# Kernel tuning notes

Measured on AMD Instinct MI355X. Metric: run time of the kernel, lower is better.

## Reference

```python
import jax
import jax.numpy as jnp
from jax import lax

D_MODEL = 2048
BATCH = 4
SEQ = 2048
DEPTH = 4

GRID_W = 64
CTX_LEN = 256
N_MIXERS = 3
EXPAND = 2
D_INNER = EXPAND * D_MODEL
HEAD_DIM = 128
N_HEADS = D_INNER // HEAD_DIM
WIN_H = 8
WIN_W = 16
RPB_H = 2 * WIN_H - 1
RPB_W = 2 * WIN_W - 1
POOL_SIZES = (2, 4, 8, 16)
N_POOL_GROUPS = len(POOL_SIZES)
POOL_GROUP = D_INNER // N_POOL_GROUPS
HGRN_HEADS = D_INNER // HEAD_DIM
HGRN_KDIM = 128
FORGET_DIM = HGRN_HEADS * HGRN_KDIM
CHUNK = 32
N_NA = (DEPTH + 2) // 3
N_POOL = (DEPTH + 1) // 3
N_HGRN = DEPTH // 3
EPS = 1e-6
MOD_STD = 0.5


def rmsnorm(x, g):
    xf = x.astype(jnp.float32)
    y = xf * lax.rsqrt(jnp.mean(xf * xf, axis=-1, keepdims=True) + EPS)
    return (y * g.astype(jnp.float32)).astype(x.dtype)


def _heads(t):
    b, n, _ = t.shape
    return t.reshape(b, n, -1, HEAD_DIM).transpose(0, 2, 1, 3)


def na_mixer(h, hc, w_in, rpb, w_out, need_ctx):
    B, T, _ = h.shape
    rows = T // GRID_W
    wh = min(WIN_H, rows)
    q, k, v, z = jnp.split(h @ w_in, 4, axis=-1)
    qc, kc, vc, zc = jnp.split(hc @ w_in, 4, axis=-1)
    sc = HEAD_DIM ** -0.5
    grid = (B, N_HEADS, rows, GRID_W, HEAD_DIM)
    qg = (_heads(q) * sc).reshape(grid)
    kg = _heads(k).reshape(grid)
    vg = _heads(v).reshape(grid)
    kch, vch = _heads(kc), _heads(vc)
    col = jnp.arange(GRID_W)
    c0 = jnp.clip(col - WIN_W // 2, 0, GRID_W - WIN_W)
    dcol = col[None, :] - col[:, None]
    col_in = (col[None, :] >= c0[:, None]) & (col[None, :] < c0[:, None] + WIN_W)
    rpb_c = rpb[:, :, jnp.clip(dcol, -(WIN_W - 1), WIN_W - 1) + (WIN_W - 1)]
    n_lat = wh * GRID_W

    def row_block(args):
        r, q_r = args
        r0 = jnp.clip(r - wh // 2, 0, rows - wh)
        k_b = lax.dynamic_slice_in_dim(kg, r0, wh, axis=2)
        v_b = lax.dynamic_slice_in_dim(vg, r0, wh, axis=2)
        drow = r0 + jnp.arange(wh) - r + (WIN_H - 1)
        bias = jnp.take(rpb_c, drow, axis=1).transpose(0, 2, 1, 3)
        s_lat = jnp.einsum('bhqd,bhrkd->bhqrk', q_r, k_b).astype(jnp.float32) + bias.astype(jnp.float32)
        s_lat = jnp.where(col_in[:, None, :], s_lat, -jnp.inf).reshape(B, N_HEADS, GRID_W, n_lat)
        s_ctx = jnp.einsum('bhqd,bhmd->bhqm', q_r, kch).astype(jnp.float32)
        p = jax.nn.softmax(jnp.concatenate([s_lat, s_ctx], axis=-1), axis=-1).astype(v_b.dtype)
        p_lat = p[..., :n_lat].reshape(B, N_HEADS, GRID_W, wh, GRID_W)
        return (jnp.einsum('bhqrk,bhrkd->bhqd', p_lat, v_b)
                + jnp.einsum('bhqm,bhmd->bhqd', p[..., n_lat:], vch))

    o = lax.map(row_block, (jnp.arange(rows), qg.transpose(2, 0, 1, 3, 4)))
    o = o.transpose(1, 0, 3, 2, 4).reshape(B, T, D_INNER)
    y = (o * jax.nn.silu(z)) @ w_out
    yc = None
    if need_ctx:
        qch = _heads(qc) * sc
        pc = jax.nn.softmax(jnp.einsum('bhqd,bhkd->bhqk', qch, kch).astype(jnp.float32), axis=-1)
        oc = jnp.einsum('bhqk,bhkd->bhqd', pc.astype(vch.dtype), vch)
        oc = oc.transpose(0, 2, 1, 3).reshape(B, -1, D_INNER)
        yc = (oc * jax.nn.silu(zc)) @ w_out
    return y, yc


def centred_mean(u, w):
    T = u.shape[1]
    cs = jnp.cumsum(u.astype(jnp.float32), axis=1)
    cs = jnp.pad(cs, ((0, 0), (1, 0), (0, 0)))
    t = jnp.arange(T)
    lo = jnp.clip(t - w // 2, 0, T)
    hi = jnp.clip(t + w - w // 2, 0, T)
    cnt = (hi - lo).astype(jnp.float32)
    return ((cs[:, hi] - cs[:, lo]) / cnt[None, :, None]).astype(u.dtype)


def _pool_branch(t, w_in, w_grp, scale, w_out):
    u, z = jnp.split(t @ w_in, 2, axis=-1)
    ug = u.reshape(u.shape[0], u.shape[1], N_POOL_GROUPS, POOL_GROUP)
    pooled = jnp.stack([centred_mean(ug[:, :, g, :], POOL_SIZES[g]) for g in range(N_POOL_GROUPS)], axis=2) - ug
    y = jnp.einsum('btgc,gce->btge', pooled, w_grp).reshape(u.shape) * scale
    return (y * jax.nn.silu(z)) @ w_out


def pool_mixer(h, hc, w_in, w_grp, scale, w_out, need_ctx):
    y = _pool_branch(h, w_in, w_grp, scale, w_out)
    yc = _pool_branch(hc, w_in, w_grp, scale, w_out) if need_ctx else None
    return y, yc


def hgrn_scan(q, k, v, logf, s0):
    B, H, N, _ = q.shape
    dv = v.shape[-1]
    nc = N // CHUNK

    def chunks(t):
        return t.astype(jnp.float32).reshape(B, H, nc, CHUNK, t.shape[-1]).transpose(2, 0, 1, 3, 4)

    lower = jnp.tril(jnp.ones((CHUNK, CHUNK), dtype=bool))[:, :, None]

    def step(S, inp):
        qc, kc, vc, lf = inp
        b = jnp.cumsum(lf, axis=2)
        diff = b[:, :, :, None, :] - b[:, :, None, :, :]
        decay = jnp.exp(jnp.where(lower, diff, -jnp.inf))
        att = jnp.einsum('bhtsk,bhsk->bhts', qc[:, :, :, None, :] * decay, kc)
        o = jnp.einsum('bhts,bhsv->bhtv', att, vc) + jnp.einsum('bhtk,bhkv->bhtv', qc * jnp.exp(b), S)
        b_end = b[:, :, -1:, :]
        S = (jnp.exp(b_end[:, :, 0, :])[..., None] * S
             + jnp.einsum('bhsk,bhsv->bhkv', kc * jnp.exp(b_end - b), vc))
        return S, o

    S, o = lax.scan(step, s0, (chunks(q), chunks(k), chunks(v), chunks(logf)))
    return o.transpose(1, 2, 0, 3, 4).reshape(B, H, N, dv), S


def _hgrn_project(t, w_in, lb):
    Bn, N, _ = t.shape
    F = FORGET_DIM
    q, a_f, a_b, v, z = jnp.split(t @ w_in, [F, 2 * F, 3 * F, 3 * F + D_INNER], axis=-1)

    def hd(a, d):
        return a.reshape(Bn, N, HGRN_HEADS, d).transpose(0, 2, 1, 3)

    f_f = lb[0] + (1.0 - lb[0]) * jax.nn.sigmoid(a_f.astype(jnp.float32))
    f_b = lb[1] + (1.0 - lb[1]) * jax.nn.sigmoid(a_b.astype(jnp.float32))
    return (hd(jax.nn.silu(q), HGRN_KDIM), hd(1.0 - f_f, HGRN_KDIM), hd(jnp.log(f_f), HGRN_KDIM),
            hd(1.0 - f_b, HGRN_KDIM), hd(jnp.log(f_b), HGRN_KDIM), hd(v, HEAD_DIM), z)


def _hgrn_out(o, z, g, w_out):
    B, H, N, dv = o.shape
    o = o.transpose(0, 2, 1, 3)
    o = o * lax.rsqrt(jnp.mean(o * o, axis=-1, keepdims=True) + EPS)
    o = (o.reshape(B, N, H * dv) * g.astype(jnp.float32)).astype(z.dtype)
    return (o * jax.nn.silu(z)) @ w_out


def hgrn_mixer(h, hc, layer, w_in, lb_raw, g_norm, w_out, need_ctx):
    probs = jax.nn.softmax(lb_raw.astype(jnp.float32), axis=1)
    lb = (jnp.cumsum(probs, axis=1) - probs[:, :1])[:, layer]
    q, kf, lff, kb, lfb, v, z = _hgrn_project(h, w_in, lb)
    qc, kfc, lffc, kbc, lfbc, vc, zc = _hgrn_project(hc, w_in, lb)
    s0 = jnp.zeros((h.shape[0], HGRN_HEADS, HGRN_KDIM, HEAD_DIM), jnp.float32)

    def flip(t):
        return jnp.flip(t, axis=2)

    oc_f, s_f = hgrn_scan(qc, kfc, vc, lffc, s0)
    oc_b, s_b = hgrn_scan(flip(qc), flip(kbc), flip(vc), flip(lfbc), s0)
    o_f, _ = hgrn_scan(q, kf, v, lff, s_f)
    o_b, _ = hgrn_scan(flip(q), flip(kb), flip(v), flip(lfb), s_b)
    y = _hgrn_out(o_f + flip(o_b), z, g_norm, w_out)
    yc = _hgrn_out(oc_f + flip(oc_b), zc, g_norm, w_out) if need_ctx else None
    return y, yc


def setup_inputs(seed: int = 0) -> dict:
    key = jax.random.key(seed)
    ks = jax.random.split(key, 20)
    f32 = jnp.float32

    def nrm(k, shape, s):
        return jax.random.normal(k, shape, f32) * s

    return {
        'x': nrm(ks[0], (BATCH, SEQ, D_MODEL), 1.0),
        'c': nrm(ks[1], (BATCH, D_MODEL), 1.0),
        'ctx': nrm(ks[2], (BATCH, CTX_LEN, D_MODEL), 1.0),
        'c_ctx': nrm(ks[3], (D_MODEL,), 1.0),
        'w_mod': nrm(ks[4], (DEPTH, D_MODEL, 3 * D_MODEL), MOD_STD * D_MODEL ** -0.5),
        'b_mod': nrm(ks[5], (DEPTH, 3 * D_MODEL), 0.02),
        'g_pre': 1.0 + nrm(ks[6], (DEPTH, D_MODEL), 0.02),
        'g_post': 1.0 + nrm(ks[7], (DEPTH, D_MODEL), 0.02),
        'na_w_in': nrm(ks[8], (N_NA, D_MODEL, 4 * D_INNER), D_MODEL ** -0.5),
        'na_rpb': nrm(ks[9], (N_NA, N_HEADS, RPB_H, RPB_W), 0.1),
        'na_w_out': nrm(ks[10], (N_NA, D_INNER, D_MODEL), D_INNER ** -0.5),
        'pool_w_in': nrm(ks[11], (N_POOL, D_MODEL, 2 * D_INNER), D_MODEL ** -0.5),
        'pool_w_grp': nrm(ks[12], (N_POOL, N_POOL_GROUPS, POOL_GROUP, POOL_GROUP), POOL_GROUP ** -0.5),
        'pool_scale': 1.0 + nrm(ks[13], (N_POOL, D_INNER), 0.02),
        'pool_w_out': nrm(ks[14], (N_POOL, D_INNER, D_MODEL), D_INNER ** -0.5),
        'hgrn_w_in': nrm(ks[15], (N_HGRN, D_MODEL, 3 * FORGET_DIM + 2 * D_INNER), D_MODEL ** -0.5),
        'hgrn_lb': nrm(ks[16], (2, DEPTH, FORGET_DIM), 0.1),
        'hgrn_gnorm': 1.0 + nrm(ks[17], (N_HGRN, D_INNER), 0.02),
        'hgrn_w_out': nrm(ks[18], (N_HGRN, D_INNER, D_MODEL), D_INNER ** -0.5),
    }


def reference(x, c, ctx, c_ctx, w_mod, b_mod, g_pre, g_post, na_w_in, na_rpb, na_w_out,
              pool_w_in, pool_w_grp, pool_scale, pool_w_out, hgrn_w_in, hgrn_lb, hgrn_gnorm, hgrn_w_out):
    xc = ctx
    for i in range(DEPTH):
        kind, j = i % N_MIXERS, i // N_MIXERS
        need_ctx = i < DEPTH - 1
        mod = jax.nn.silu(c) @ w_mod[i] + b_mod[i]
        shift, scale, gate = jnp.split(mod[:, None, :], 3, axis=-1)
        modc = jax.nn.silu(c_ctx) @ w_mod[i] + b_mod[i]
        shift_c, scale_c, gate_c = jnp.split(modc, 3, axis=-1)
        h = rmsnorm(x, g_pre[i]) * (1.0 + scale) + shift
        hc = rmsnorm(xc, g_pre[i]) * (1.0 + scale_c) + shift_c
        if kind == 0:
            y, yc = na_mixer(h, hc, na_w_in[j], na_rpb[j], na_w_out[j], need_ctx)
        elif kind == 1:
            y, yc = pool_mixer(h, hc, pool_w_in[j], pool_w_grp[j], pool_scale[j], pool_w_out[j], need_ctx)
        else:
            y, yc = hgrn_mixer(h, hc, i, hgrn_w_in[j], hgrn_lb, hgrn_gnorm[j], hgrn_w_out[j], need_ctx)
        x = x + gate * rmsnorm(y, g_post[i])
        if need_ctx:
            xc = xc + gate_c * rmsnorm(yc, g_post[i])
    return x
```

## Files before the change

### kernel.hip

```cpp
#ifndef DBG_NL
#define DBG_NL 4
#endif
#include <hip/hip_runtime.h>
#include <hip/hip_cooperative_groups.h>
#include <cstdio>
#include <cstdint>
namespace cg = cooperative_groups;

#define LAS __attribute__((address_space(3)))
#define GAS __attribute__((address_space(1)))
typedef unsigned short bf16_t;
typedef short bf16x8 __attribute__((ext_vector_type(8)));
typedef float f32x4 __attribute__((ext_vector_type(4)));
typedef unsigned u32x4 __attribute__((ext_vector_type(4)));
typedef unsigned u32x2 __attribute__((ext_vector_type(2)));

constexpr int DM = 2048, NB = 4, SEQ = 2048, CTX = 256, DI = 4096;
constexpr int MLAT = NB * SEQ, MCTX = NB * CTX, MTOT = MLAT + MCTX;
constexpr float EPS = 1e-6f;
constexpr int NTHR = 512, NWAVES = 8;
constexpr int LDS_BYTES = 147456;

constexpr size_t MiB = 1u << 20;
constexpr size_t WS_MOD = 1 * MiB;
// ... 174 lines not shown
__device__ __forceinline__ const char* unit_a(const LAS unsigned char* jt, const Unit& u, size_t tstep) {
    const LAS unsigned char* jp = jt + u.job * 128;
    return (const char*)jl_p(jp + 0) + (size_t)(u.pn / jl_i(jp + 24)) * jl_p(jp + 32) * 2 + (size_t)u.pm * tstep;
}
__device__ __forceinline__ const char* unit_b(const LAS unsigned char* jt, const Unit& u, size_t tstep) {
    const LAS unsigned char* jp = jt + u.job * 128;
    return (const char*)jl_p(jp + 8) + (size_t)u.pn * tstep;
}

__device__ __forceinline__ void gemm_phase(LAS unsigned char* lds, const LAS unsigned char* jt, const int K, const int n0, const int n1, const int G, const int c) {
    int tid_ = threadIdx.x; asm volatile("" : "+v"(tid_));
    const int tid = tid_, wid = __builtin_amdgcn_readfirstlane(tid >> 6), lane = tid & 63, wr = wid >> 2, wc = wid & 3, fr = lane & 15, fq = lane >> 4;
    const int nt = K / BK;
    unsigned voffA[2], voffB[2];
#pragma unroll
    for (int i = 0; i < 2; ++i) { int R, C; stage_rc(tid * 16 + i * 8192, R, C); const int Rb = (R & ~31) + perm32(R & 31);
        voffA[i] = (unsigned)(R * K + C) * 2u; voffB[i] = (unsigned)(Rb * K + C) * 2u; }
    const size_t kstep = (size_t)(BK * 2);
    const size_t hstep = (size_t)HALF * K * 2;
    const size_t tstep = 2 * hstep;
    const unsigned ldsw = (unsigned)wid * 1024u;
    const int aoff = lds_byte(wr * 64 + fr, fq * 8), boff = lds_byte(wc * 32 + fr, fq * 8);
#define PG8_SA(b, h) (((b) * 2 + (h)) * HTB)
#define PG8_SB(b, h) ((4 + (b) * 2 + (h)) * HTB)
#define PG8_STAGE(bufoff, gbase, voff) do { _Pragma("unroll") for (int _i = 0; _i < 2; ++_i) \
        __builtin_amdgcn_global_load_lds((const unsigned*)((const char*)(gbase) + (voff)[_i]), (LAS unsigned*)(lds + (bufoff) + ldsw + _i * 8192), 16, 0, 0); } while (0)
#define PG8_LDA(dst, b, h) do { _Pragma("unroll") for (int m = 0; m < 4; ++m) _Pragma("unroll") for (int k = 0; k < 2; ++k) dst[m][k] = *(const LAS bf16x8*)(lds + PG8_SA(b, h) + aoff + m * 2048 + k * 1024); } while (0)
#define PG8_LDB(dst, b, h) do { _Pragma("unroll") for (int n = 0; n < 2; ++n) _Pragma("unroll") for (int k = 0; k < 2; ++k) dst[n][k] = *(const LAS bf16x8*)(lds + PG8_SB(b, h) + boff + n * 2048 + k * 1024); } while (0)
#define PG8_MMA(ai, bj, At, Bt) do { __builtin_amdgcn_s_setprio(1); _Pragma("unroll") for (int m = 0; m < 4; ++m) _Pragma("unroll") for (int n = 0; n < 2; ++n) _Pragma("unroll") for (int k = 0; k < 2; ++k) \
        acc[ai][bj][m][n] = __builtin_amdgcn_mfma_f32_16x16x32_bf16(Bt[n][k], At[m][k], acc[ai][bj][m][n], 0, 0, 0); __builtin_amdgcn_s_setprio(0); } while (0)
#define PG8_WAIT_V(n) asm volatile("s_waitcnt vmcnt(" #n ")" ::: "memory")
#define PG8_WAIT_L(n) asm volatile("s_waitcnt lgkmcnt(" #n ")" ::: "memory")
#define PG8_BAR __builtin_amdgcn_s_barrier()
#define PG8_SCHED __builtin_amdgcn_sched_barrier(0)
#define PG8_UA(u) unit_a(jt, (u), tstep)
#define PG8_UB(u) unit_b(jt, (u), tstep)
    Unit cur, nxt; int ui = 0;
    if (!next_unit(0, G, c, jt, n0, n1, cur)) return;
    f32x4 acc[2][2][4][2];
#pragma unroll
    for (int a = 0; a < 2; ++a)
#pragma unroll
        for (int b = 0; b < 2; ++b)
#pragma unroll
            for (int m = 0; m < 4; ++m)
#pragma unroll
                for (int n = 0; n < 2; ++n) acc[a][b][m][n] = (f32x4){0.f, 0.f, 0.f, 0.f};
    bf16x8 At[4][2], B0[2][2], B1[2][2];
    const char* cA = PG8_UA(cur); const char* cB = PG8_UB(cur);
    PG8_STAGE(PG8_SB(0, 0), cB, voffB); PG8_STAGE(PG8_SB(0, 1), cB + hstep, voffB); PG8_STAGE(PG8_SA(0, 0), cA, voffA); PG8_STAGE(PG8_SA(0, 1), cA + hstep, voffA);
    if (wr == 1) PG8_BAR;
    PG8_WAIT_V(2); PG8_BAR;
    PG8_STAGE(PG8_SB(1, 0), cB + kstep, voffB); PG8_STAGE(PG8_SA(1, 0), cA + kstep, voffA); PG8_STAGE(PG8_SB(1, 1), cB + hstep + kstep, voffB);
    PG8_WAIT_V(6); PG8_BAR;
    for (;;) {
        const bool has_next = next_unit(ui + 1, G, c, jt, n0, n1, nxt);
        const char* nA = cA; const char* nB = cB;
        if (has_next) { nA = PG8_UA(nxt); nB = PG8_UB(nxt); }
        for (int t = 0; t < nt; t += 2) {
            const bool last = (t == nt - 2);
            const char* a1 = cA + (size_t)(t + 1) * kstep;
            const char* a2 = last ? nA : cA + (size_t)(t + 2) * kstep; const char* b2 = last ? nB : cB + (size_t)(t + 2) * kstep;
            const char* a3 = a2 + kstep; const char* b3 = b2 + kstep;
            PG8_LDB(B0, 0, 0); PG8_LDB(B1, 0, 1); PG8_SCHED; PG8_LDA(At, 0, 0); PG8_STAGE(PG8_SA(1, 1), a1 + hstep, voffA);
            PG8_WAIT_V(8); PG8_WAIT_L(0); PG8_BAR; PG8_MMA(0, 0, At, B0); PG8_MMA(0, 1, At, B1); PG8_BAR; PG8_SCHED;
            PG8_LDA(At, 0, 1); PG8_STAGE(PG8_SB(0, 0), b2, voffB); PG8_STAGE(PG8_SB(0, 1), b2 + hstep, voffB); PG8_STAGE(PG8_SA(0, 0), a2, voffA);
            PG8_WAIT_V(8); PG8_WAIT_L(0); PG8_BAR; PG8_MMA(1, 0, At, B0); PG8_MMA(1, 1, At, B1); PG8_BAR; PG8_SCHED;
            PG8_LDB(B0, 1, 0); PG8_LDB(B1, 1, 1); PG8_SCHED; PG8_LDA(At, 1, 0); PG8_STAGE(PG8_SA(0, 1), a2 + hstep, voffA);
            PG8_WAIT_V(8); PG8_WAIT_L(0); PG8_BAR; PG8_MMA(0, 0, At, B0); PG8_MMA(0, 1, At, B1); PG8_BAR; PG8_SCHED;
            PG8_LDA(At, 1, 1); PG8_STAGE(PG8_SB(1, 0), b3, voffB); PG8_STAGE(PG8_SB(1, 1), b3 + hstep, voffB); PG8_STAGE(PG8_SA(1, 0), a3, voffA);
            PG8_WAIT_V(8); PG8_WAIT_L(0); PG8_BAR; PG8_MMA(1, 0, At, B0); PG8_MMA(1, 1, At, B1); PG8_BAR; PG8_SCHED;
        }
        if (wr == 0) PG8_BAR;
        epilogue(acc, jt, cur, wr, wc, fr, fq);
        if (!has_next) break;
#pragma unroll
        for (int a = 0; a < 2; ++a)
#pragma unroll
            for (int b = 0; b < 2; ++b)
#pragma unroll
                for (int m = 0; m < 4; ++m)
#pragma unroll
                    for (int n = 0; n < 2; ++n) acc[a][b][m][n] = (f32x4){0.f, 0.f, 0.f, 0.f};
        cur = nxt; cA = nA; cB = nB; ++ui;
        if (wr == 1) PG8_BAR;
    }
    PG8_WAIT_V(0);
    PG8_BAR;
#undef PG8_SA
#undef PG8_SB
#undef PG8_STAGE
#undef PG8_LDA
#undef PG8_LDB
#undef PG8_MMA
#undef PG8_WAIT_V
#undef PG8_WAIT_L
#undef PG8_BAR
#undef PG8_SCHED
#undef PG8_UA
#undef PG8_UB
}
}

struct Args {
    const float* in[19]; float* out; unsigned char* ws;
};

__device__ __forceinline__ void tr_item(const float* __restrict__ W, int K, int N, bf16_t* WT, int segperm, LAS float* scr, int item, int lane) {
    const int nblk = N >> 6, kb = item / nblk, nb = item - kb * nblk, k0 = kb << 6, n0 = nb << 6;
    const float* src = W + (size_t)k0 * N + n0 + lane;
#pragma unroll 16
    for (int i = 0; i < 64; ++i) scr[i * 65 + lane] = src[(size_t)i * N];
    LDS_WAIT();
    const int seg = n0 >> 12, dseg = (segperm >> (4 * seg)) & 15, drow0 = n0 + (dseg - seg) * 4096;
    const int c = lane & 7;
#pragma unroll
    for (int j = 0; j < 8; ++j) {
        const int n = (lane >> 3) + 8 * j; const LAS float* s = scr + (8 * c) * 65 + n;
        u32x4 o; o.x = pk2(s[0], s[65]); o.y = pk2(s[130], s[195]); o.z = pk2(s[260], s[325]); o.w = pk2(s[390], s[455]);
        *(u32x4*)(WT + (size_t)(drow0 + n) * K + k0 + 8 * c) = o;
    }
    LDS_WAIT();
}

__device__ __forceinline__ void transpose_layer(const Args& a, int layer, LAS unsigned char* lds, int gw, int NGW, int wave, int lane) {
    LAS float* scr = (LAS float*)(lds + wave * 16640);
    bf16_t* WIN = (bf16_t*)(a.ws + WS_WIN); bf16_t* WOUT = (bf16_t*)(a.ws + WS_WOUT); bf16_t* WG = (bf16_t*)(a.ws + WS_WG);
    const int kind = layer % 3, j = layer / 3;
    if (kind == 0) {
        const float* win = a.in[8] + (size_t)j * DM * 16384; const float* wout = a.in[10] + (size_t)j * DI * DM;
        const int n_in = (DM / 64) * (16384 / 64), n_out = (DI / 64) * (DM / 64);
        for (int it = gw; it < n_in + n_out; it += NGW) {
            if (it < n_in) tr_item(win, DM, 16384, WIN, 0x2310, scr, it, lane);
            else tr_item(wout, DI, DM, WOUT, 0x43210, scr, it - n_in, lane);
        }
    } else if (kind == 1) {
        const float* win = a.in[11]; const float* wg = a.in[12]; const float* wout = a.in[14];
        const int n_in = (DM / 64) * (8192 / 64), n_g = 16 * 16, n_out = (DI / 64) * (DM / 64);
        for (int it = gw; it < n_in + 4 * n_g + n_out; it += NGW) {
            if (it < n_in) tr_item(win, DM, 8192, WIN, 0x43210, scr, it, lane);
            else if (it < n_in + 4 * n_g) { const int g = (it - n_in) / n_g, r = (it - n_in) % n_g; tr_item(wg + (size_t)g * 1024 * 1024, 1024, 1024, WG + (size_t)g * 1024 * 1024, 0x43210, scr, r, lane); }
            else tr_item(wout, DI, DM, WOUT, 0x43210, scr, it - n_in - 4 * n_g, lane);
        }
    } else {
        const float* win = a.in[15]; const float* wout = a.in[18];
        const int n_in = (DM / 64) * (20480 / 64), n_out = (DI / 64) * (DM / 64);
        for (int it = gw; it < n_in + n_out; it += NGW) {
            if (it < n_in) tr_item(win, DM, 20480, WIN, 0x34210, scr, it, lane);
            else tr_item(wout, DI, DM, WOUT, 0x43210, scr, it - n_in, lane);
        }
    }
}

__device__ __forceinline__ void row_phase(const Args& a, int li, int gw, int NGW, int lane) {
    const float* MOD = (const float*)(a.ws + WS_MOD);
    float* XC = (float*)(a.ws + WS_XC); bf16_t* H = (bf16_t*)(a.ws + WS_H);
    const bf16_t* Y = (const bf16_t*)(a.ws + WS_S0 + 5 * SLOT);
    const int nrows = (li == 4) ? MLAT : MTOT;
    for (int row = gw; row < nrows; row += NGW) {
        const bool lat = row < MLAT;
        const int mr = lat ? (row >> 11) : 4;
        float* xrow = lat ? a.out + (size_t)row * DM : XC + (size_t)(row - MLAT) * DM;
        f32x4 xv[8];
        if (li == 0) {
            const float* src = lat ? a.in[0] + (size_t)row * DM : a.in[2] + (size_t)(row - MLAT) * DM;
#pragma unroll
            for (int j = 0; j < 8; ++j) xv[j] = *(const f32x4*)(src + 4 * lane + 256 * j);
#pragma unroll
            for (int j = 0; j < 8; ++j) *(f32x4*)(xrow + 4 * lane + 256 * j) = xv[j];
        } else {
            const bool upd = !(li == 4 && !lat);
#pragma unroll
            for (int j = 0; j < 8; ++j) xv[j] = *(const f32x4*)(xrow + 4 * lane + 256 * j);
            if (upd) {
                const bf16_t* yrow = Y + (size_t)row * DM;
                const float* gate = MOD + (size_t)((li - 1) * 5 + mr) * 6144 + 4096;
                const float* gpost = a.in[7] + (size_t)(li - 1) * DM;
                f32x4 yv[8]; float ss = 0.f;
#pragma unroll
                for (int j = 0; j < 8; ++j) { const u32x2 yw = *(const u32x2*)(yrow + 4 * lane + 256 * j); yv[j] = (f32x4){bflo(yw.x), bfhi(yw.x), bflo(yw.y), bfhi(yw.y)}; ss += (yv[j].x * yv[j].x + yv[j].y * yv[j].y) + (yv[j].z * yv[j].z + yv[j].w * yv[j].w); }
                const float rstd = rsqrtf(wave_sum(ss) * (1.0f / DM) + EPS);
#pragma unroll
                for (int j = 0; j < 8; ++j) {
                    const f32x4 g = *(const f32x4*)(gate + 4 * lane + 256 * j), gp = *(const f32x4*)(gpost + 4 * lane + 256 * j);
                    xv[j] += g * (yv[j] * rstd * gp);
                    *(f32x4*)(xrow + 4 * lane + 256 * j) = xv[j];
                }
            }
        }
        if (li < 4) {
            float ss = 0.f;
#pragma unroll
            for (int j = 0; j < 8; ++j) ss += (xv[j].x * xv[j].x + xv[j].y * xv[j].y) + (xv[j].z * xv[j].z + xv[j].w * xv[j].w);
            const float rstd = rsqrtf(wave_sum(ss) * (1.0f / DM) + EPS);
            const float* shift = MOD + (size_t)(li * 5 + mr) * 6144; const float* scale = shift + 2048;
            const float* gpre = a.in[6] + (size_t)li * DM;
            bf16_t* hrow = H + (size_t)row * DM;
#pragma unroll
            for (int j = 0; j < 8; ++j) {
                const f32x4 sh = *(const f32x4*)(shift + 4 * lane + 256 * j), sc = *(const f32x4*)(scale + 4 * lane + 256 * j), gp = *(const f32x4*)(gpre + 4 * lane + 256 * j);
                const f32x4 hv = (xv[j] * rstd * gp) * (1.0f + sc) + sh;
                u32x2 w; w.x = pk2(hv.x, hv.y); w.y = pk2(hv.z, hv.w);
                *(u32x2*)(hrow + 4 * lane + 256 * j) = w;
            }
        }
    }
}

__device__ __forceinline__ void init_phase(const Args& a, LAS unsigned char* lds, int G) {
    LAS float* sc = (LAS float*)lds;
    LAS float* red = sc + 5 * 2048;
    const int tid = my_tid();
    float* MOD = (float*)(a.ws + WS_MOD); float* LB = (float*)(a.ws + WS_LB);
    for (int e = tid; e < 5 * 2048; e += NTHR) { const int r = e >> 11, k = e & 2047; const float v = r < 4 ? a.in[1][r * 2048 + k] : a.in[3][k]; sc[e] = silu_f(v); }
    __syncthreads();
    for (int item = blockIdx.x; item < 384; item += G) {
        const int layer = item / 96, n0 = (item % 96) * 64, ks = tid >> 6, nn = tid & 63;
        float acc0 = 0.f, acc1 = 0.f, acc2 = 0.f, acc3 = 0.f, acc4 = 0.f;
        const float* wp = a.in[4] + ((size_t)layer * 2048 + ks * 256) * 6144 + n0 + nn;
        const LAS float* sp = sc + ks * 256;
#pragma unroll 32
        for (int kk = 0; kk < 256; ++kk) {
            const float w = wp[(size_t)kk * 6144];
            acc0 += sp[kk] * w; acc1 += sp[2048 + kk] * w; acc2 += sp[4096 + kk] * w; acc3 += sp[6144 + kk] * w; acc4 += sp[8192 + kk] * w;
        }
        red[(ks * 5 + 0) * 64 + nn] = acc0; red[(ks * 5 + 1) * 64 + nn] = acc1; red[(ks * 5 + 2) * 64 + nn] = acc2; red[(ks * 5 + 3) * 64 + nn] = acc3; red[(ks * 5 + 4) * 64 + nn] = acc4;
        __syncthreads();
        if (tid < 320) {
            const int r = tid >> 6, n2 = tid & 63; float s = 0.f;
#pragma unroll
            for (int k8 = 0; k8 < 8; ++k8) s += red[(k8 * 5 + r) * 64 + n2];
            MOD[(size_t)(layer * 5 + r) * 6144 + n0 + n2] = s + a.in[5][layer * 6144 + n0 + n2];
        }
        __syncthreads();
    }
    const int gt = blockIdx.x * NTHR + tid;
    if (gt < 2 * 4096) {
        const int d = gt >> 12, f = gt & 4095; const float* p = a.in[16] + (size_t)d * 4 * 4096 + f;
        const float l0 = p[0], l1 = p[4096], l2 = p[8192], l3 = p[12288];
        const float mx = fmaxf(fmaxf(l0, l1), fmaxf(l2, l3));
        const float e0 = expf(l0 - mx), e1 = expf(l1 - mx), e2 = expf(l2 - mx), e3 = expf(l3 - mx);
        LB[gt] = (e1 + e2) / (e0 + e1 + e2 + e3);
    }
}

typedef float f32x16 __attribute__((ext_vector_type(16)));
__device__ __forceinline__ void attn_phase(const Args& a, int layer, LAS unsigned char* lds, int G, int need_ctx) {
    const int tid = my_tid(), wave = __builtin_amdgcn_readfirstlane(tid >> 6), lane = tid & 63, q = lane & 31, hh = lane >> 5;
    const bf16_t* Q = (const bf16_t*)(a.ws + WS_S0); const bf16_t* Kp = (const bf16_t*)(a.ws + WS_S0 + SLOT);
    const bf16_t* SZ = (const bf16_t*)(a.ws + WS_S0 + 2 * SLOT); const bf16_t* Vt = (const bf16_t*)(a.ws + WS_S0 + 3 * SLOT);
    bf16_t* GT = (bf16_t*)(a.ws + WS_S0 + 4 * SLOT);
    const float* rpb = a.in[9] + (size_t)(layer / 3) * 32 * 465;
    LAS float* rp = (LAS float*)(lds + wave * 2048);
    const int gw = blockIdx.x * NWAVES + wave, NGW = G * NWAVES;
    const int nlat = 8192, ntask = nlat + (need_ctx ? 1024 : 0);
    const int sig = (q & 19) | ((q & 8) >> 1) | ((q & 4) << 1);
    for (int task = gw; task < ntask; task += NGW) {
        const bool lat = task < nlat;
        int b, h, r = 0, j = 0, qtok;
        if (lat) { j = task & 3; r = 2 * ((task >> 2) & 15); h = (task >> 6) & 31; b = task >> 11; qtok = b * SEQ + (r + (q >> 4)) * 64 + 16 * j + (q & 15); }
        else { const int t2 = task - nlat; h = (t2 >> 3) & 31; b = t2 >> 8; qtok = MLAT + b * CTX + 32 * (t2 & 7) + q; }
        bf16x8 qf[8];
#pragma unroll
        for (int c = 0; c < 8; ++c) qf[c] = *(const bf16x8*)(Q + (size_t)qtok * DI + h * 128 + 16 * c + 8 * hh);
        if (lat) {
            LDS_WAIT();
            for (int e = lane; e < 465; e += 64) rp[e] = rpb[h * 465 + e];
            LDS_WAIT();
        }
        const int r0a = min(max(r - 4, 0), 24), r0b = min(max(r - 3, 0), 24), nband = lat ? (r0b + 8 - r0a) : 0;
        const int qr = r + (q >> 4), myr0 = (q >> 4) ? r0b : r0a;
        const int cw = min(max(16 * j - 8, 0), 32), qcol = 16 * j + (q & 15), c0 = min(max(qcol - 8, 0), 48);
        const int nst = nband + 8;
        const int kb_lat = b * SEQ + r0a * 64 + cw, kb_ctx = MLAT + b * CTX;
        const bf16_t* kbase = Kp + (size_t)h * 1024 + (size_t)(sig >> 3) * 32768 + (sig & 7) * 16 + 8 * hh;
        const bf16_t* vbase = Vt + (size_t)h * 1024 + (size_t)hh * 32768 + q * 8;
        float m_run = -1e30f, l_run = 0.f;
        f32x16 OT[4];
#pragma unroll
        for (int d = 0; d < 4; ++d)
#pragma unroll
            for (int t = 0; t < 16; ++t) OT[d][t] = 0.f;
        bf16x8 kreg[8], vreg[8];
        { const int kb0 = nband ? kb_lat : kb_ctx;
#pragma unroll
          for (int c = 0; c < 8; ++c) kreg[c] = *(const bf16x8*)(kbase + (size_t)(kb0 >> 3) * 32768 + 128 * c); }
        for (int st = 0; st < nst; ++st) {
            const bool isl = st < nband;
            const int keybase = isl ? kb_lat + st * 64 : kb_ctx + 32 * (st - nband);
#pragma unroll
            for (int d = 0; d < 4; ++d)
#pragma unroll
                for (int s2 = 0; s2 < 2; ++s2) vreg[d * 2 + s2] = *(const bf16x8*)(vbase + (size_t)(keybase >> 3) * 32768 + s2 * 65536 + d * 256);
            f32x16 sc;
#pragma unroll
            for (int t = 0; t < 16; ++t) sc[t] = 0.f;
#pragma unroll
            for (int c = 0; c < 8; ++c) sc = __builtin_amdgcn_mfma_f32_32x32x16_bf16(kreg[c], qf[c], sc, 0, 0, 0);
            if (st + 1 < nst) {
                const int kn = (st + 1 < nband) ? kb_lat + (st + 1) * 64 : kb_ctx + 32 * (st + 1 - nband);
#pragma unroll
                for (int c = 0; c < 8; ++c) kreg[c] = *(const bf16x8*)(kbase + (size_t)(kn >> 3) * 32768 + 128 * c);
            }
            if (isl) {
                const int kr = r0a + st; const bool rowok = (kr >= myr0) && (kr < myr0 + 8);
                const int brow = (kr - qr + 7) * 31 - qcol + 15;
#pragma unroll
                for (int t = 0; t < 16; ++t) {
                    const int kc = cw + 16 * (t >> 3) + 8 * hh + (t & 7); const bool valid = rowok && (kc >= c0) && (kc < c0 + 16);
                    const float bias = rp[valid ? (brow + kc) : 0];
                    sc[t] = valid ? sc[t] + bias : -3.0e38f;
                }
            }
            float mx = sc[0];
#pragma unroll
            for (int t = 1; t < 16; ++t) mx = fmaxf(mx, sc[t]);
            mx = fmaxf(mx, __shfl_xor(mx, 32));
            const float m_new = fmaxf(m_run, mx), alpha = __expf(m_run - m_new);
            float rs = 0.f;
#pragma unroll
            for (int t = 0; t < 16; ++t) { sc[t] = __expf(sc[t] - m_new); rs += sc[t]; }
            rs += __shfl_xor(rs, 32);
            l_run = l_run * alpha + rs; m_run = m_new;
            union { u32x4 u; bf16x8 v; } P0, P1;
            P0.u.x = pk2(sc[0], sc[1]); P0.u.y = pk2(sc[2], sc[3]); P0.u.z = pk2(sc[4], sc[5]); P0.u.w = pk2(sc[6], sc[7]);
            P1.u.x = pk2(sc[8], sc[9]); P1.u.y = pk2(sc[10], sc[11]); P1.u.z = pk2(sc[12], sc[13]); P1.u.w = pk2(sc[14], sc[15]);
#pragma unroll
            for (int d = 0; d < 4; ++d) {
#pragma unroll
                for (int t = 0; t < 16; ++t) OT[d][t] *= alpha;
                OT[d] = __builtin_amdgcn_mfma_f32_32x32x16_bf16(vreg[d * 2 + 0], P0.v, OT[d], 0, 0, 0);
                OT[d] = __builtin_amdgcn_mfma_f32_32x32x16_bf16(vreg[d * 2 + 1], P1.v, OT[d], 0, 0, 0);
            }
        }
        const float inv = 1.0f / l_run;
        const size_t obase = (size_t)qtok * DI + h * 128 + 4 * hh;
#pragma unroll
        for (int d = 0; d < 4; ++d)
#pragma unroll
            for (int g4 = 0; g4 < 4; ++g4) {
                const size_t o = obase + 32 * d + 8 * g4;
                const u32x2 z = *(const u32x2*)(SZ + o);
                u32x2 w; w.x = pk2(OT[d][4 * g4 + 0] * inv * bflo(z.x), OT[d][4 * g4 + 1] * inv * bfhi(z.x)); w.y = pk2(OT[d][4 * g4 + 2] * inv * bflo(z.y), OT[d][4 * g4 + 3] * inv * bfhi(z.y));
                *(u32x2*)(GT + o) = w;
            }
    }
}

__device__ __forceinline__ void pool_phase(const Args& a, int G) {
    const bf16_t* U = (const bf16_t*)(a.ws + WS_S0); bf16_t* Pg = (bf16_t*)(a.ws + WS_S0 + SLOT);
    const int gt = blockIdx.x * NTHR + my_tid(), gsz = G * NTHR;
    for (int idx = gt; idx < MTOT * 512; idx += gsz) {
        const int row = idx >> 9, cv = idx & 511, col = cv * 8, g = col >> 10, hw = 1 << g;
        int t, T, base;
        if (row < MLAT) { t = row & 2047; T = SEQ; base = row - t; } else { const int r2 = row - MLAT; t = r2 & 255; T = CTX; base = row - t; }
        const int lo = max(t - hw, 0), hi = min(t + hw, T);
// ... 144 lines not shown
}

#define XB_TMO      128
#define XB_XCNT(j)  (256  + 64 * (j))
#define XB_XSUB(j)  (1280 + 64 * (j))
#define XB_XGEN(j)  (2304 + 64 * (j))
#define XB_TOP      3328
#define XB_TOPGEN   3392
#define XCD_BAR_WORDS 3456
#define XB_SPIN_CAP (1u << 18)

__device__ __forceinline__ unsigned xb_ld(unsigned* p)              { return __hip_atomic_load(p, __ATOMIC_RELAXED, __HIP_MEMORY_SCOPE_AGENT); }
__device__ __forceinline__ unsigned xb_add(unsigned* p, unsigned v) { return __hip_atomic_fetch_add(p, v, __ATOMIC_RELAXED, __HIP_MEMORY_SCOPE_AGENT); }
__device__ __forceinline__ unsigned xb_xcc_id() { return (unsigned)__builtin_amdgcn_s_getreg((3 << 11) | 20) & 0xFu; }
#define XB_SPIN(cond, bar) do { unsigned _sp = 0; while (cond) { __builtin_amdgcn_s_sleep(1); \
    if ((++_sp & 255u) == 0u) { if (xb_ld(&(bar)[XB_TMO])) break; if (_sp > XB_SPIN_CAP) { atomicAdd(&(bar)[XB_TMO], 1u); break; } } } } while (0)

struct XcdBarrier {
    unsigned* bar; unsigned x;
    volatile LAS unsigned* st;
};

__device__ __forceinline__ XcdBarrier xcd_barrier_post(unsigned* bar, volatile LAS unsigned* st) {
    XcdBarrier b; b.bar = bar; b.x = xb_xcc_id(); b.st = st;
    if (threadIdx.x == 0) (void)xb_add(&bar[XB_XCNT(b.x)], 1u);
    return b;
}
__device__ __forceinline__ void xcd_barrier_complete(unsigned* bar, unsigned x, unsigned& nloc, unsigned& nx) {
    const unsigned G = gridDim.x * gridDim.y * gridDim.z;
    unsigned sum, cnt, mine, sp = 0u;
    for (;;) {
        sum = 0u; cnt = 0u; mine = 0u;
#pragma unroll
        for (unsigned j = 0; j < 16; ++j) { const unsigned c = xb_ld(&bar[XB_XCNT(j)]); sum += c; cnt += (c > 0u) ? 1u : 0u; mine = (j == x) ? c : mine; }
        if (sum == G) break;
        __builtin_amdgcn_s_sleep(1);
        if ((++sp & 255u) == 0u) { if (xb_ld(&bar[XB_TMO])) break; if (sp > XB_SPIN_CAP) { atomicAdd(&bar[XB_TMO], 1u); break; } }
    }
    nloc = mine > 0u ? mine : 1u; nx = cnt > 0u ? cnt : 1u;
}

__device__ __forceinline__ void xcd_barrier(const XcdBarrier& b) {
    asm volatile("s_waitcnt vmcnt(0)" ::: "memory");
    __syncthreads();
    if (threadIdx.x == 0) {
        unsigned* bar = b.bar;
        __builtin_amdgcn_s_waitcnt(0);
        unsigned nloc = b.st[0], nx = b.st[1];
        if (nloc == 0u) { xcd_barrier_complete(bar, b.x, nloc, nx); b.st[0] = nloc; b.st[1] = nx; }
        const unsigned old = xb_add(&bar[XB_XSUB(b.x)], 1u);
        const unsigned gen = old / nloc;
        if (old + 1u == (gen + 1u) * nloc) {
            __builtin_amdgcn_fence(__ATOMIC_RELEASE, "agent");
            asm volatile("s_waitcnt vmcnt(0)" ::: "memory");
            const unsigned og = xb_add(&bar[XB_TOP], 1u);
            const unsigned tg = og / nx;
            if (og + 1u == (tg + 1u) * nx) xb_add(&bar[XB_TOPGEN], 1u);
            else XB_SPIN(xb_ld(&bar[XB_TOPGEN]) == tg, bar);
            __builtin_amdgcn_fence(__ATOMIC_ACQUIRE, "agent");
            xb_add(&bar[XB_XGEN(b.x)], 1u);
            asm volatile("s_waitcnt vmcnt(0)" ::: "memory");
        } else {
            XB_SPIN(xb_ld(&bar[XB_XGEN(b.x)]) == gen, bar);
            __builtin_amdgcn_fence(__ATOMIC_ACQUIRE, "agent");
            asm volatile("s_waitcnt vmcnt(0)" ::: "memory");
        }
    }
    __syncthreads();
}


enum { OP_INIT = 0, OP_ROW = 1, OP_G1 = 2, OP_ATT = 3, OP_POOL = 4, OP_GG = 5, OP_SCAN = 6, OP_GATE = 7, OP_G2 = 8, OP_FINAL = 9 };
constexpr int NPHASE = 20;
constexpr int JOB_OFF = LDS_BYTES - 4096;
constexpr int BAR_ST_OFF = LDS_BYTES - 16;

__global__ void __launch_bounds__(NTHR, 2) fwd_mega(Args a0) {
    extern __shared__ __attribute__((aligned(16))) unsigned char lds_raw[];
    LAS unsigned char* lds = (LAS unsigned char*)lds_raw;
    cg::grid_group grid = cg::this_grid();
    const int G = gridDim.x, bid = blockIdx.x;
    if (a0.ws == nullptr) grid.sync();
    if (threadIdx.x == 0) {
        unsigned char* ws = a0.ws;
        bf16_t* H = (bf16_t*)(ws + WS_H); bf16_t* WIN = (bf16_t*)(ws + WS_WIN); bf16_t* WOUT = (bf16_t*)(ws + WS_WOUT); bf16_t* WG = (bf16_t*)(ws + WS_WG);
        const float* LB = (const float*)(ws + WS_LB);
        const int BIG = 1 << 30;
#define SLW(i) (ws + WS_S0 + (size_t)(i) * SLOT)
#define JW(gi, J0, J1, K, n0, n1) do { LAS unsigned char* p_ = lds + JOB_OFF + (gi) * 256; pg8::job_write(p_, J0); pg8::job_write(p_ + 128, J1); *(LAS int*)(p_ + 96) = (K); *(LAS int*)(p_ + 100) = (n0); *(LAS int*)(p_ + 104) = (n1); } while (0)
        const pg8::Job na0{H, WIN, 36, 48, BIG, 0, 4096, 0x271, SLW(0), SLW(1), SLW(2), nullptr, DI, nullptr, nullptr};
        const pg8::Job na1{WIN + (size_t)12288 * DM, H, 16, 36, BIG, 0, BIG, 0x8, SLW(3), nullptr, nullptr, nullptr, MTOT, nullptr, nullptr};
        const pg8::Job g2a{(const bf16_t*)SLW(4), WOUT, 36, 8, BIG, 0, BIG, 0x0, SLW(5), nullptr, nullptr, nullptr, DM, nullptr, nullptr};
        const pg8::Job g2c{(const bf16_t*)SLW(0), WOUT, 36, 8, BIG, 0, BIG, 0x0, SLW(5), nullptr, nullptr, nullptr, DM, nullptr, nullptr};
        const pg8::Job g2l{(const bf16_t*)SLW(4), WOUT, 32, 8, BIG, 0, BIG, 0x0, SLW(5), nullptr, nullptr, nullptr, DM, nullptr, nullptr};
        const pg8::Job p0{H, WIN, 36, 32, BIG, 0, 4096, 0x20, SLW(0), SLW(2), nullptr, nullptr, DI, nullptr, nullptr};
        const pg8::Job pg{(const bf16_t*)SLW(1), WG, 36, 16, 4, (size_t)MTOT * 1024, BIG, 0x6, SLW(4), nullptr, nullptr, nullptr, DI, a0.in[13], (const bf16_t*)SLW(2)};
        const pg8::Job h0{H, WIN, 36, 64, BIG, 0, 4096, 0x2432, SLW(0), SLW(5), SLW(7), SLW(2), DI, LB, nullptr};
        const pg8::Job h1{WIN + (size_t)16384 * DM, H, 16, 36, BIG, 0, BIG, 0x0, SLW(3), nullptr, nullptr, nullptr, MTOT, nullptr, nullptr};
        JW(0, na0, na1, DM, 36 * 48, 16 * 36); JW(1, g2a, g2a, DI, 36 * 8, 0);
        JW(2, p0, p0, DM, 36 * 32, 0); JW(3, pg, pg, 1024, 36 * 16, 0); JW(4, g2a, g2a, DI, 36 * 8, 0);
        JW(5, h0, h1, DM, 36 * 64, 16 * 36); JW(6, g2c, g2c, DI, 36 * 8, 0);
        JW(7, na0, na1, DM, 36 * 48, 16 * 36); JW(8, g2l, g2l, DI, 32 * 8, 0);
#undef JW
#undef SLW
    }
    {
        volatile LAS unsigned* st0 = (volatile LAS unsigned*)(lds + BAR_ST_OFF);
        if (threadIdx.x < 2) st0[threadIdx.x] = 0u;
        __syncthreads();
    }
    const XcdBarrier xbar = xcd_barrier_post((unsigned*)a0.ws, (volatile LAS unsigned*)(lds + BAR_ST_OFF));
#define SL(i) (ws + WS_S0 + (size_t)(i) * SLOT)
    const int BIG = 1 << 30;

    for (int ph = 0; ph < NPHASE; ++ph) {
        int li, op;
        if (ph == 0) { li = 0; op = OP_INIT; }
        else if (ph < 5) { li = 0; const int k = ph - 1; op = k == 0 ? OP_ROW : (k == 1 ? OP_G1 : (k == 2 ? OP_ATT : OP_G2)); }
        else if (ph < 10) { li = 1; const int k = ph - 5; op = k == 0 ? OP_ROW : (k == 1 ? OP_G1 : (k == 2 ? OP_POOL : (k == 3 ? OP_GG : OP_G2))); }
        else if (ph < 15) { li = 2; const int k = ph - 10; op = k == 0 ? OP_ROW : (k == 1 ? OP_G1 : (k == 2 ? OP_SCAN : (k == 3 ? OP_GATE : OP_G2))); }
        else if (ph < 19) { li = 3; const int k = ph - 15; op = k == 0 ? OP_ROW : (k == 1 ? OP_G1 : (k == 2 ? OP_ATT : OP_G2)); }
        else { li = 4; op = OP_FINAL; }
        const int kind = li % 3; const bool need_ctx = li < 3;
#if DBG_NL < 4
        if (li > DBG_NL || (li == DBG_NL && op != OP_ROW)) continue;
#endif
        int zero_ = 0; LAUNDER_S(zero_);
        Args a = a0;
#pragma unroll
        for (int i = 0; i < 19; ++i) a.in[i] = a0.in[i] + zero_;
        a.out = a0.out + zero_; a.ws = a0.ws + zero_;
        unsigned char* ws = a.ws;
        int tid_ = threadIdx.x; asm volatile("" : "+v"(tid_));
        const int tid = tid_, wave = __builtin_amdgcn_readfirstlane(tid >> 6), lane = tid & 63;
        const int gw = bid * NWAVES + wave, NGW = G * NWAVES;
        int gK = 0, gn0 = 0, gn1 = 0; const LAS unsigned char* jt = lds + JOB_OFF;
        if (op == OP_INIT) {
#ifdef ZERO_WS
            {
                u32x4* p = (u32x4*)(ws + WS_MOD); const size_t n16 = (WS_END - WS_MOD) / 16;
                for (size_t i = (size_t)bid * NTHR + tid; i < n16; i += (size_t)G * NTHR) p[i] = (u32x4){0u, 0u, 0u, 0u};
            }
#endif
#ifndef NO_MISC
            init_phase(a, lds, G);
            __syncthreads();
            transpose_layer(a, 0, lds, gw, NGW, wave, lane);
#ifdef PROBE_TR
            transpose_layer(a, 0, lds, gw, NGW, wave, lane);
#endif
#endif
        } else if (op == OP_ROW || op == OP_FINAL) {
#ifndef NO_MISC
            row_phase(a, li, gw, NGW, lane);
            if (li > 0 && li < 4) transpose_layer(a, li, lds, gw, NGW, wave, lane);
#ifdef PROBE_TR
            if (li > 0 && li < 4) transpose_layer(a, li, lds, gw, NGW, wave, lane);
#endif
#endif
        } else if (op == OP_ATT) {
#ifndef NO_ATTN
            attn_phase(a, li, lds, G, need_ctx ? 1 : 0);
#ifdef PROBE_ATT
            attn_phase(a, li, lds, G, need_ctx ? 1 : 0);
#endif
#endif
        } else if (op == OP_POOL) {
#ifndef NO_MISC
            pool_phase(a, G);
#endif
        } else if (op == OP_SCAN) {
#ifndef NO_SCAN
            scan_phase(a, lds, G);
#ifdef PROBE_SCAN
            scan_phase(a, lds, G);
#endif
#endif
        } else if (op == OP_GATE) {
#ifndef NO_MISC
            hgate_phase(a, G);
#endif
        } else {
            const int gi = li == 0 ? (op == OP_G1 ? 0 : 1) : (li == 1 ? (op == OP_G1 ? 2 : (op == OP_GG ? 3 : 4)) : (li == 2 ? (op == OP_G1 ? 5 : 6) : (op == OP_G1 ? 7 : 8)));
            jt = lds + JOB_OFF + gi * 256;
            gK = pg8::jl_i(jt + 96); gn0 = pg8::jl_i(jt + 100); gn1 = pg8::jl_i(jt + 104);
        }
#ifndef NO_GEMM
        if (gK) pg8::gemm_phase(lds, jt, gK, gn0, gn1, G, bid);
#ifdef PROBE_G2
        if (gK && op == OP_G2) { __syncthreads(); pg8::gemm_phase(lds, jt, gK, gn0, gn1, G, bid); }
#endif
#endif
        if (ph + 1 < NPHASE) xcd_barrier(xbar);
    }
#undef SL
}

extern "C" void kernel_launch(void* const* d_in, const int* in_sizes, int n_in, void* d_out, int out_size, void* d_ws, size_t ws_size, hipStream_t stream) {
    static int grid = 0;
    if (grid == 0) {
        if (n_in != 19 || out_size != MLAT * DM || ws_size < WS_END) { fprintf(stderr, "kernel_launch: unexpected shapes n_in %d out %d ws %zu (need %zu)\n", n_in, out_size, ws_size, (size_t)WS_END); grid = -1; return; }
        int dev = 0, cus = 0, per_cu = 0;
        (void)hipGetDevice(&dev);
        (void)hipDeviceGetAttribute(&cus, hipDeviceAttributeMultiprocessorCount, dev);
        (void)hipFuncSetAttribute((const void*)fwd_mega, hipFuncAttributeMaxDynamicSharedMemorySize, LDS_BYTES);
        (void)hipOccupancyMaxActiveBlocksPerMultiprocessor(&per_cu, (const void*)fwd_mega, NTHR, LDS_BYTES);
        fprintf(stderr, "cus %d per_cu %d ws %zu\n", cus, per_cu, ws_size);
        grid = cus > 0 ? cus : 256;
    }
    if (grid < 0) return;
    (void)hipMemsetAsync(d_ws, 0, 65536, stream);
    Args a{};
    for (int i = 0; i < 19; ++i) a.in[i] = (const float*)d_in[i];
    a.out = (float*)d_out; a.ws = (unsigned char*)d_ws;
    void* args[] = {&a};
    hipError_t e = hipLaunchCooperativeKernel((const void*)fwd_mega, dim3(grid), dim3(NTHR), args, LDS_BYTES, stream);
    if (e != hipSuccess) fprintf(stderr, "cooperative launch failed: %s (grid %d)\n", hipGetErrorString(e), grid);
}
```

Measured before the change: 4.067 ms.

## Stage per-layer modulation vectors in LDS and block rows per workgroup in row phase

```diff
diff --git a/kernel.hip b/kernel.hip
--- a/kernel.hip
+++ b/kernel.hip
@@ -350,56 +350,71 @@
     }
 }
 
-__device__ __forceinline__ void row_phase(const Args& a, int li, int gw, int NGW, int lane) {
+__device__ __forceinline__ void row_phase(const Args& a, int li, LAS unsigned char* lds, int G, int tid, int wave, int lane) {
+    LAS f32x4* V = (LAS f32x4*)lds;
     const float* MOD = (const float*)(a.ws + WS_MOD);
     float* XC = (float*)(a.ws + WS_XC); bf16_t* H = (bf16_t*)(a.ws + WS_H);
     const bf16_t* Y = (const bf16_t*)(a.ws + WS_S0 + 5 * SLOT);
-    const int nrows = (li == 4) ? MLAT : MTOT;
-    for (int row = gw; row < nrows; row += NGW) {
-        const bool lat = row < MLAT;
-        const int mr = lat ? (row >> 11) : 4;
-        float* xrow = lat ? a.out + (size_t)row * DM : XC + (size_t)(row - MLAT) * DM;
-        f32x4 xv[8];
-        if (li == 0) {
-            const float* src = lat ? a.in[0] + (size_t)row * DM : a.in[2] + (size_t)(row - MLAT) * DM;
-#pragma unroll
-            for (int j = 0; j < 8; ++j) xv[j] = *(const f32x4*)(src + 4 * lane + 256 * j);
-#pragma unroll
-            for (int j = 0; j < 8; ++j) *(f32x4*)(xrow + 4 * lane + 256 * j) = xv[j];
-        } else {
-            const bool upd = !(li == 4 && !lat);
-#pragma unroll
-            for (int j = 0; j < 8; ++j) xv[j] = *(const f32x4*)(xrow + 4 * lane + 256 * j);
-            if (upd) {
+    for (int rb = blockIdx.x; rb < 256; rb += G) {
+        const int mrl = rb >> 6;
+        __syncthreads();
+        {
+            const int c4 = 4 * tid;
+            if (li > 0) {
+                const f32x4 gp = *(const f32x4*)(a.in[7] + (size_t)(li - 1) * DM + c4);
+                const f32x4 gl = *(const f32x4*)(MOD + (size_t)((li - 1) * 5 + mrl) * 6144 + 4096 + c4), gc = *(const f32x4*)(MOD + (size_t)((li - 1) * 5 + 4) * 6144 + 4096 + c4);
+                V[0 * 512 + tid] = gl * gp; V[1 * 512 + tid] = gc * gp;
+            }
+            if (li < 4) {
+                const f32x4 gpre = *(const f32x4*)(a.in[6] + (size_t)li * DM + c4);
+                const float* ml = MOD + (size_t)(li * 5 + mrl) * 6144 + c4; const float* mc = MOD + (size_t)(li * 5 + 4) * 6144 + c4;
+                V[2 * 512 + tid] = gpre * (1.0f + *(const f32x4*)(ml + 2048)); V[3 * 512 + tid] = gpre * (1.0f + *(const f32x4*)(mc + 2048));
+                V[4 * 512 + tid] = *(const f32x4*)ml; V[5 * 512 + tid] = *(const f32x4*)mc;
+            }
+        }
+        __syncthreads();
+        const int nr = (li == 4) ? 4 : (wave < 4 ? 5 : 4);
+        for (int k = 0; k < nr; ++k) {
+            const bool lat = k < 4;
+            const int row = lat ? rb * 32 + wave * 4 + k : MLAT + rb * 4 + wave;
+            const LAS f32x4* Vr = V + (lat ? 0 : 512) + lane;
+            float* xrow = lat ? a.out + (size_t)row * DM : XC + (size_t)(row - MLAT) * DM;
+            f32x4 xv[8];
+            if (li == 0) {
+                const float* src = lat ? a.in[0] + (size_t)row * DM : a.in[2] + (size_t)(row - MLAT) * DM;
+#pragma unroll
+                for (int j = 0; j < 8; ++j) xv[j] = *(const f32x4*)(src + 4 * lane + 256 * j);
+#pragma unroll
+                for (int j = 0; j < 8; ++j) *(f32x4*)(xrow + 4 * lane + 256 * j) = xv[j];
+            } else {
                 const bf16_t* yrow = Y + (size_t)row * DM;
-                const float* gate = MOD + (size_t)((li - 1) * 5 + mr) * 6144 + 4096;
-                const float* gpost = a.in[7] + (size_t)(li - 1) * DM;
+                u32x2 yw[8];
+#pragma unroll
+                for (int j = 0; j < 8; ++j) xv[j] = *(const f32x4*)(xrow + 4 * lane + 256 * j);
+#pragma unroll
+                for (int j = 0; j < 8; ++j) yw[j] = *(const u32x2*)(yrow + 4 * lane + 256 * j);
                 f32x4 yv[8]; float ss = 0.f;
 #pragma unroll
-                for (int j = 0; j < 8; ++j) { const u32x2 yw = *(const u32x2*)(yrow + 4 * lane + 256 * j); yv[j] = (f32x4){bflo(yw.x), bfhi(yw.x), bflo(yw.y), bfhi(yw.y)}; ss += (yv[j].x * yv[j].x + yv[j].y * yv[j].y) + (yv[j].z * yv[j].z + yv[j].w * yv[j].w); }
+                for (int j = 0; j < 8; ++j) { yv[j] = (f32x4){bflo(yw[j].x), bfhi(yw[j].x), bflo(yw[j].y), bfhi(yw[j].y)}; ss += (yv[j].x * yv[j].x + yv[j].y * yv[j].y) + (yv[j].z * yv[j].z + yv[j].w * yv[j].w); }
                 const float rstd = rsqrtf(wave_sum(ss) * (1.0f / DM) + EPS);
 #pragma unroll
                 for (int j = 0; j < 8; ++j) {
-                    const f32x4 g = *(const f32x4*)(gate + 4 * lane + 256 * j), gp = *(const f32x4*)(gpost + 4 * lane + 256 * j);
-                    xv[j] += g * (yv[j] * rstd * gp);
+                    xv[j] += Vr[0 * 512 + 64 * j] * (yv[j] * rstd);
                     *(f32x4*)(xrow + 4 * lane + 256 * j) = xv[j];
                 }
             }
-        }
-        if (li < 4) {
-            float ss = 0.f;
-#pragma unroll
-            for (int j = 0; j < 8; ++j) ss += (xv[j].x * xv[j].x + xv[j].y * xv[j].y) + (xv[j].z * xv[j].z + xv[j].w * xv[j].w);
-            const float rstd = rsqrtf(wave_sum(ss) * (1.0f / DM) + EPS);
-            const float* shift = MOD + (size_t)(li * 5 + mr) * 6144; const float* scale = shift + 2048;
-            const float* gpre = a.in[6] + (size_t)li * DM;
-            bf16_t* hrow = H + (size_t)row * DM;
-#pragma unroll
-            for (int j = 0; j < 8; ++j) {
-                const f32x4 sh = *(const f32x4*)(shift + 4 * lane + 256 * j), sc = *(const f32x4*)(scale + 4 * lane + 256 * j), gp = *(const f32x4*)(gpre + 4 * lane + 256 * j);
-                const f32x4 hv = (xv[j] * rstd * gp) * (1.0f + sc) + sh;
-                u32x2 w; w.x = pk2(hv.x, hv.y); w.y = pk2(hv.z, hv.w);
-                *(u32x2*)(hrow + 4 * lane + 256 * j) = w;
+            if (li < 4) {
+                float ss = 0.f;
+#pragma unroll
+                for (int j = 0; j < 8; ++j) ss += (xv[j].x * xv[j].x + xv[j].y * xv[j].y) + (xv[j].z * xv[j].z + xv[j].w * xv[j].w);
+                const float rstd = rsqrtf(wave_sum(ss) * (1.0f / DM) + EPS);
+                bf16_t* hrow = H + (size_t)row * DM;
+#pragma unroll
+                for (int j = 0; j < 8; ++j) {
+                    const f32x4 hv = (xv[j] * rstd) * Vr[2 * 512 + 64 * j] + Vr[4 * 512 + 64 * j];
+                    u32x2 w; w.x = pk2(hv.x, hv.y); w.y = pk2(hv.z, hv.w);
+                    *(u32x2*)(hrow + 4 * lane + 256 * j) = w;
+                }
             }
         }
     }
@@ -850,7 +865,8 @@
 #endif
         } else if (op == OP_ROW || op == OP_FINAL) {
 #ifndef NO_MISC
-            row_phase(a, li, gw, NGW, lane);
+            row_phase(a, li, lds, G, tid, wave, lane);
+            __syncthreads();
             if (li > 0 && li < 4) transpose_layer(a, li, lds, gw, NGW, wave, lane);
 #ifdef PROBE_TR
             if (li > 0 && li < 4) transpose_layer(a, li, lds, gw, NGW, wave, lane);
```

Result: no change. 4.013 ms (-1.3%).
